# Performance work log

Measured on AMD Instinct MI355X. Metric: run time of the kernel, lower is better.

The kernel has to match this reference:

```python
import math
import jax
import jax.numpy as jnp
from jax import lax
import numpy as np

D_MODEL = 1024
BATCH = 8
SEQ = 4096
DEPTH = 2

GRID_W = 64
CTX_LEN = 256
RMS_EPS = 1e-6
ROPE_THETA = 10000.0
Q_BLOCK = 128

POOL_WINDOWS = (2, 4, 8, 16)
POOL_GROUPS = 4
POOL_WIDTH = 512
POOL_GROUP_DIM = POOL_WIDTH // POOL_GROUPS

DIFF_HEADS = 4
DIFF_QK_DIM = 64
DIFF_V_DIM = 2 * DIFF_QK_DIM
DIFF_QK_WIDTH = 2 * DIFF_HEADS * DIFF_QK_DIM
DIFF_WIDTH = DIFF_HEADS * DIFF_V_DIM

MLA_HEADS = 4
MLA_Q_RANK = 512
MLA_KV_RANK = 256
MLA_NOPE_DIM = 128
MLA_ROPE_DIM = 64
MLA_V_DIM = 128
MLA_WIDTH = MLA_HEADS * MLA_V_DIM

HG_HEADS = 4
HG_K_DIM = 128
HG_V_DIM = 128
HG_QK_WIDTH = HG_HEADS * HG_K_DIM
HG_WIDTH = HG_HEADS * HG_V_DIM
HG_CHUNK = 64

D_FF = 2816
CONV_WIDTH = 3

MIX_WIDTH = POOL_WIDTH + DIFF_WIDTH
EVEN_IN = POOL_WIDTH + 2 * DIFF_QK_WIDTH + DIFF_WIDTH
ODD_IN = MLA_Q_RANK + MLA_KV_RANK + MLA_ROPE_DIM + 3 * HG_QK_WIDTH + 2 * HG_WIDTH
N_EVEN = (DEPTH + 1) // 2
N_ODD = DEPTH // 2


def _rmsnorm(x, g):
    xf = x.astype(jnp.float32)
    y = xf * lax.rsqrt(jnp.mean(xf * xf, axis=-1, keepdims=True) + RMS_EPS)
    return (y * g.astype(jnp.float32)).astype(x.dtype)


def _modulation(cond, w, b):
    m = jax.nn.silu(cond) @ w + b
    m = m.reshape(m.shape[:-1] + (6, 1, D_MODEL))
    return jnp.moveaxis(m, -3, 0)


def _modulate(h, shift, scale):
    return h * (1 + scale) + shift


def _axial_rope_tables(n_tokens, rot_dim, dtype):
    rows = n_tokens // GRID_W
    pos_row = jnp.repeat(jnp.arange(rows), GRID_W)
    pos_col = jnp.tile(jnp.arange(GRID_W), rows)
    axis_dim = rot_dim // 2
    inv_freq = ROPE_THETA ** (-jnp.arange(0, axis_dim, 2, dtype=jnp.float32) / axis_dim)
    ang = jnp.stack([pos_row, pos_col], axis=-1).astype(jnp.float32)[..., None] * inv_freq
    return jnp.cos(ang).astype(dtype), jnp.sin(ang).astype(dtype)


def _apply_axial_rope(x, cos, sin):
    r = x.shape[-1]
    xr = x.reshape(x.shape[:-1] + (2, 2, r // 4))
    bshape = (1, cos.shape[0]) + (1,) * (x.ndim - 3) + (2, r // 4)
    cs = cos.reshape(bshape)
    sn = sin.reshape(bshape)
    x1 = xr[..., 0, :]
    x2 = xr[..., 1, :]
    out = jnp.stack([x1 * cs - x2 * sn, x2 * cs + x1 * sn], axis=-2)
    return out.reshape(x.shape)


def _query_blocks(a):
    b, n = a.shape[:2]
    return jnp.moveaxis(a.reshape((b, n // Q_BLOCK, Q_BLOCK) + a.shape[2:]), 1, 0)


def _merge_blocks(o):
    o = jnp.moveaxis(o, 0, 1)
    return o.reshape((o.shape[0], o.shape[1] * o.shape[2]) + o.shape[3:])


def _multiscale_pool(u):
    b, n, _ = u.shape
    ug = u.reshape(b, n, POOL_GROUPS, POOL_GROUP_DIM).astype(jnp.float32)
    csum = jnp.concatenate([jnp.zeros((b, 1, POOL_GROUPS, POOL_GROUP_DIM), jnp.float32),
                            jnp.cumsum(ug, axis=1)], axis=1)
    half = jnp.array(POOL_WINDOWS, jnp.int32) // 2
    t = jnp.arange(n, dtype=jnp.int32)[:, None]
    lo = jnp.clip(t - half, 0, n)
    hi = jnp.clip(t + half, 0, n)
    grp = jnp.arange(POOL_GROUPS, dtype=jnp.int32)[None, :]
    win_sum = csum[:, hi, grp] - csum[:, lo, grp]
    mean = win_sum / (hi - lo).astype(jnp.float32)[None, :, :, None]
    return (mean - ug).astype(u.dtype)


def _diff_attention(q, k, v, lam):
    scale = DIFF_QK_DIM ** -0.5

    def one(qblk):
        bsz = qblk.shape[0]
        s = jnp.einsum('bqhd,bkhd->bhqk', qblk, k).astype(jnp.float32) * scale
        p = jax.nn.softmax(s, axis=-1).reshape(bsz, DIFF_HEADS, 2, Q_BLOCK, -1)
        a = p[:, :, 0] - lam * p[:, :, 1]
        return jnp.einsum('bhqk,bkhe->bqhe', a.astype(v.dtype), v)

    return _merge_blocks(lax.map(one, _query_blocks(q)))


def _mla_attention(q_nope, q_rope, k_nope, k_rope, v):
    scale = (MLA_NOPE_DIM + MLA_ROPE_DIM) ** -0.5

    def one(blk):
        qn, qr = blk
        s = jnp.einsum('bqhd,bkhd->bhqk', qn, k_nope) + jnp.einsum('bqhr,bkr->bhqk', qr, k_rope)
        p = jax.nn.softmax(s.astype(jnp.float32) * scale, axis=-1)
        return jnp.einsum('bhqk,bkhv->bqhv', p.astype(v.dtype), v)

    return _merge_blocks(lax.map(one, (_query_blocks(q_nope), _query_blocks(q_rope))))


def _hgrn_scan(q, k, v, log_f, s0):
    b, n = q.shape[:2]
    n_chunks = n // HG_CHUNK

    def chunks(a):
        return jnp.moveaxis(a.reshape((b, n_chunks, HG_CHUNK) + a.shape[2:]), 1, 0)

    tri = jnp.tril(jnp.ones((HG_CHUNK, HG_CHUNK), bool))[None, :, :, None, None]

    def step(s, inp):
        qc, kc, vc, gc = inp
        cum = jnp.cumsum(gc, axis=1)
        o_inter = jnp.einsum('bthk,bhkv->bthv', qc * jnp.exp(cum), s)
        rel = jnp.where(tri, cum[:, :, None] - cum[:, None, :], -jnp.inf)
        scores = jnp.einsum('bthk,bshk,btshk->bhts', qc, kc, jnp.exp(rel))
        o_intra = jnp.einsum('bhts,bshv->bthv', scores, vc)
        last = cum[:, -1]
        s_new = jnp.exp(last)[..., None] * s + jnp.einsum(
            'bshk,bshv->bhkv', kc * jnp.exp(last[:, None] - cum), vc)
        return s_new, o_inter + o_intra

    s_fin, o = lax.scan(step, s0, (chunks(q), chunks(k), chunks(v), chunks(log_f)))
    return _merge_blocks(o), s_fin


def _hgrn_direction(q_c, q_l, i_c, i_l, fr_c, fr_l, lb, reverse):
    def gates(fr):
        f = lb + (1.0 - lb) * jax.nn.sigmoid(fr)
        return 1.0 - f, jnp.log(f)

    def orient(a):
        return jnp.flip(a, axis=1) if reverse else a

    k_c, lf_c = gates(fr_c)
    k_l, lf_l = gates(fr_l)
    s0 = jnp.zeros((q_l.shape[0], HG_HEADS, HG_K_DIM, HG_V_DIM), jnp.float32)
    o_c, s_c = _hgrn_scan(orient(q_c), orient(k_c), orient(i_c), orient(lf_c), s0)
    o_l, _ = _hgrn_scan(orient(q_l), orient(k_l), orient(i_l), orient(lf_l), s_c)
    return orient(o_c), orient(o_l)


def _even_mixer(h_c, h_l, w_in, pool_w, pool_scale, lam_vec, subln, w_out, lam_init, cos, sin, need_ctx):
    lam_vec = lam_vec.astype(jnp.float32)
    lam = (jnp.exp(jnp.sum(lam_vec[0] * lam_vec[1])) - jnp.exp(jnp.sum(lam_vec[2] * lam_vec[3]))
           + lam_init)
    split_at = [POOL_WIDTH, POOL_WIDTH + DIFF_QK_WIDTH, POOL_WIDTH + 2 * DIFF_QK_WIDTH]

    def project(h):
        b, n = h.shape[:2]
        u, q, k, v = jnp.split(h @ w_in, split_at, axis=-1)
        return (u, q.reshape(b, n, 2 * DIFF_HEADS, DIFF_QK_DIM), k.reshape(b, n, 2 * DIFF_HEADS, DIFF_QK_DIM),
                v.reshape(b, n, DIFF_HEADS, DIFF_V_DIM))

    def pool_branch(u):
        b, n = u.shape[:2]
        d = _multiscale_pool(u).reshape(b, n, POOL_GROUPS, POOL_GROUP_DIM)
        y = jnp.einsum('blgc,gcd->blgd', d, pool_w).reshape(b, n, POOL_WIDTH)
        return y * pool_scale

    def diff_branch(q, k, v):
        b, n = q.shape[:2]
        o = _diff_attention(q, k, v, lam)
        return (_rmsnorm(o, subln) * (1.0 - lam_init)).reshape(b, n, DIFF_WIDTH)

    u_c, q_c, k_c, v_c = project(h_c)
    u_l, q_l, k_l, v_l = project(h_l)
    q_l = _apply_axial_rope(q_l, cos, sin)
    k_l = _apply_axial_rope(k_l, cos, sin)
    k_all = jnp.concatenate([k_c, k_l], axis=1)
    v_all = jnp.concatenate([v_c, v_l], axis=1)
    y_l = jnp.concatenate([pool_branch(u_l), diff_branch(q_l, k_all, v_all)], axis=-1) @ w_out
    y_c = None
    if need_ctx:
        y_c = jnp.concatenate([pool_branch(u_c), diff_branch(q_c, k_c, v_c)], axis=-1) @ w_out
    return y_c, y_l


def _odd_mixer(h_c, h_l, w_in, q_norm, w_uq, kv_norm, w_ukv, hg_norm, lbs, w_out, cos, sin, need_ctx):
    split_at = np.cumsum([MLA_Q_RANK, MLA_KV_RANK, MLA_ROPE_DIM, HG_QK_WIDTH, HG_QK_WIDTH,
                          HG_QK_WIDTH, HG_WIDTH]).tolist()

    def project(h):
        b, n = h.shape[:2]
        cq, ckv, kr, hq, hf_fwd, hf_bwd, hi, hg = jnp.split(h @ w_in, split_at, axis=-1)
        q = (_rmsnorm(cq, q_norm) @ w_uq).reshape(b, n, MLA_HEADS, MLA_NOPE_DIM + MLA_ROPE_DIM)
        kv = (_rmsnorm(ckv, kv_norm) @ w_ukv).reshape(b, n, MLA_HEADS, MLA_NOPE_DIM + MLA_V_DIM)
        ks = (b, n, HG_HEADS, HG_K_DIM)
        vs = (b, n, HG_HEADS, HG_V_DIM)
        hgrn = (jax.nn.silu(hq).reshape(ks).astype(jnp.float32), hf_fwd.reshape(ks).astype(jnp.float32),
                hf_bwd.reshape(ks).astype(jnp.float32), hi.reshape(vs).astype(jnp.float32), hg.reshape(vs))
        return (q[..., :MLA_NOPE_DIM], q[..., MLA_NOPE_DIM:], kv[..., :MLA_NOPE_DIM],
                kv[..., MLA_NOPE_DIM:], kr, hgrn)

    qn_c, qr_c, kn_c, v_c, kr_c, hg_c = project(h_c)
    qn_l, qr_l, kn_l, v_l, kr_l, hg_l = project(h_l)
    qr_l = _apply_axial_rope(qr_l, cos, sin)
    kr_l = _apply_axial_rope(kr_l, cos, sin)
    mla_l = _mla_attention(qn_l, qr_l, jnp.concatenate([kn_c, kn_l], axis=1),
                           jnp.concatenate([kr_c, kr_l], axis=1), jnp.concatenate([v_c, v_l], axis=1))

    oc_f, ol_f = _hgrn_direction(hg_c[0], hg_l[0], hg_c[3], hg_l[3], hg_c[1], hg_l[1],
                                 lbs[0].reshape(HG_HEADS, HG_K_DIM), False)
    oc_b, ol_b = _hgrn_direction(hg_c[0], hg_l[0], hg_c[3], hg_l[3], hg_c[2], hg_l[2],
                                 lbs[1].reshape(HG_HEADS, HG_K_DIM), True)

    def hgrn_readout(o, gate):
        b, n = gate.shape[:2]
        return (_rmsnorm(o.astype(gate.dtype), hg_norm) * jax.nn.silu(gate)).reshape(b, n, HG_WIDTH)

    def merge(mla, hg_out):
        b, n = mla.shape[:2]
        return jnp.concatenate([mla.reshape(b, n, MLA_WIDTH), hg_out], axis=-1) @ w_out

    y_l = merge(mla_l, hgrn_readout(ol_f + ol_b, hg_l[4]))
    y_c = None
    if need_ctx:
# ... rest of the reference not shown
```

## Files before the change

kernel.hip:

```cpp
#include <hip/hip_runtime.h>
#include <hip/hip_fp16.h>
#include <hip/hip_cooperative_groups.h>
#include <cstdio>
#include <cstdint>
namespace cg = cooperative_groups;

#define DI __device__ __forceinline__
typedef unsigned short u16;
typedef __attribute__((ext_vector_type(8))) short bf16x8;
typedef __attribute__((ext_vector_type(16))) float f32x16;
typedef __attribute__((ext_vector_type(4))) unsigned u32x4;
typedef __attribute__((ext_vector_type(2))) unsigned u32x2;

constexpr int D = 1024, NB = 8, SEQ = 4096, CTX = 256, LT = 4352, M = NB * LT, DFF = 2816;
constexpr float EPS = 1e-6f;
constexpr float LOG2E = 1.4426950408889634f;
constexpr float QS_DIFF = 0.125f * LOG2E;
constexpr float QS_MLA = 0.07216878364870323f * LOG2E;
constexpr int NTHR = 256;

constexpr size_t SZ_WT_OUT = 2ull * 1024 * 1024 * 2;
constexpr size_t SZ_WT_F1 = 5632ull * 1024 * 2;
constexpr size_t SZ_WT_F2 = 1024ull * 2816 * 2;
constexpr size_t SZ_WT_EV = 2048ull * 1024 * 2;
constexpr size_t SZ_WT_OD = 3456ull * 1024 * 2;
constexpr size_t SZ_WT_UQ = 768ull * 512 * 2;
constexpr size_t SZ_WT_UKV = 1024ull * 256 * 2;
constexpr size_t SZ_WT_POOL = 4ull * 128 * 128 * 2;
constexpr size_t SZ_MOD = 2ull * 9 * 6144 * 4;
constexpr size_t SZ_ROPE = 2ull * 1024 * 4;
constexpr size_t SZ_LB = 1024 * 4;
constexpr size_t SZ_LAM = 256;
constexpr size_t SZ_XC = 2048ull * 1024 * 4;
constexpr size_t SZ_H = (size_t)M * 1024 * 2;
constexpr size_t SZ_M512 = (size_t)M * 512 * 2;

constexpr size_t OFF_WT_OUT = 0;
constexpr size_t OFF_WT_F1 = OFF_WT_OUT + SZ_WT_OUT;
constexpr size_t OFF_WT_F2 = OFF_WT_F1 + SZ_WT_F1;
constexpr size_t OFF_WT_EV = OFF_WT_F2 + SZ_WT_F2;
constexpr size_t OFF_WT_OD = OFF_WT_EV + SZ_WT_EV;
constexpr size_t OFF_WT_UQ = OFF_WT_OD + SZ_WT_OD;
constexpr size_t OFF_WT_UKV = OFF_WT_UQ + SZ_WT_UQ;
constexpr size_t OFF_WT_POOL = OFF_WT_UKV + SZ_WT_UKV;
constexpr size_t OFF_MOD = OFF_WT_POOL + SZ_WT_POOL;
constexpr size_t OFF_ROPE = OFF_MOD + SZ_MOD;
constexpr size_t OFF_LB = OFF_ROPE + SZ_ROPE;
constexpr size_t OFF_LAM = OFF_LB + SZ_LB;
constexpr size_t OFF_XC = OFF_LAM + SZ_LAM;
constexpr size_t OFF_H = OFF_XC + SZ_XC;
constexpr size_t OFF_R = OFF_H + SZ_H;
constexpr size_t R_U = 0;
constexpr size_t R_Q0 = R_U + SZ_M512;
constexpr size_t R_K0 = R_Q0 + SZ_M512;
constexpr size_t R_VT0 = R_K0 + SZ_M512;
constexpr size_t R_MIX0 = R_VT0 + SZ_M512;
constexpr size_t R_Y0 = R_MIX0 + SZ_H;
constexpr size_t R_G0 = 0;
constexpr size_t R_MIX1 = 0;
constexpr size_t R_CQ = 0;
constexpr size_t R_CKV = SZ_M512;
constexpr size_t R_KF = SZ_H;
constexpr size_t SZ_KF = 8ull * 4 * LT * 192 * 2;
constexpr size_t R_VT1 = R_KF + SZ_KF;
constexpr size_t R_HQ = R_VT1 + SZ_M512;
constexpr size_t R_LF = R_HQ + SZ_M512;
constexpr size_t R_HI = R_LF + 2 * SZ_M512;
constexpr size_t R_HG = R_HI + SZ_M512;
constexpr size_t R_OH = R_HG + SZ_M512;
constexpr size_t R_END1 = R_OH + 2 * SZ_M512;
constexpr size_t R_Y1 = R_KF;
constexpr size_t SZ_Y = (size_t)M * 1024 * 4;
constexpr size_t R_G1 = R_Y1 + SZ_Y;
constexpr size_t SZ_G = (size_t)M * DFF * 2;
constexpr size_t R_SIZE = (R_G1 + SZ_G > R_END1) ? (R_G1 + SZ_G) : R_END1;
constexpr size_t WS_NEEDED = OFF_R + R_SIZE;
static_assert(R_Y0 + SZ_Y <= R_SIZE, "layer0 region");
static_assert(R_G0 + SZ_G <= R_Y0, "G0 overlap");
static_assert(WS_NEEDED <= 536870912ull, "ws too big");

struct Params {
  const float* in[25];
  float* out;
  char* ws;
  int ph_lo, ph_hi;
};

constexpr int SMEM_BYTES = 73728;
constexpr int LDT = 72;
constexpr int CLD = 132;

DI int otid() { int t = threadIdx.x; asm volatile("" : "+v"(t)); return t; }
DI u16 f2bf(float x) { return __builtin_bit_cast(u16, (__bf16)x); }
DI unsigned pk2(float a, float b) { return (unsigned)f2bf(a) | ((unsigned)f2bf(b) << 16); }
DI float bflo(unsigned u) { return __uint_as_float(u << 16); }
DI float bfhi(unsigned u) { return __uint_as_float(u & 0xffff0000u); }
DI float bf2f(u16 v) { return __uint_as_float(((unsigned)v) << 16); }
DI float h2f(u16 v) { return __half2float(__ushort_as_half(v)); }
DI u16 f2h(float x) { return __half_as_ushort(__float2half(x)); }
DI float siluf(float x) { return x / (1.f + __expf(-x)); }
DI float wave_sum(float v) {
#pragma unroll
  for (int o = 32; o > 0; o >>= 1) v += __shfl_xor(v, o);
  return v;
}
DI u32x4 pack8(const float* v) {
  u32x4 o;
  o[0] = pk2(v[0], v[1]); o[1] = pk2(v[2], v[3]); o[2] = pk2(v[4], v[5]); o[3] = pk2(v[6], v[7]);
  return o;
}
DI int crow(int reg, int h) { return (reg & 3) + 8 * (reg >> 2) + 4 * h; }
#define MFMA32(a, b, c) __builtin_amdgcn_mfma_f32_32x32x16_bf16((a), (b), (c), 0, 0, 0)

struct Bufs {
  char* ws;
#define BUFP(T, name, off) DI T* name##_() const { return (T*)(ws + (off)); }
  BUFP(u16, wt_out, OFF_WT_OUT) BUFP(u16, wt_f1, OFF_WT_F1) BUFP(u16, wt_f2, OFF_WT_F2) BUFP(u16, wt_ev, OFF_WT_EV)
  BUFP(u16, wt_od, OFF_WT_OD) BUFP(u16, wt_uq, OFF_WT_UQ) BUFP(u16, wt_ukv, OFF_WT_UKV) BUFP(u16, wt_pool, OFF_WT_POOL)
  BUFP(float, mod, OFF_MOD) BUFP(float, ropec, OFF_ROPE) BUFP(float, ropes, OFF_ROPE + 4096) BUFP(float, lb, OFF_LB)
  BUFP(float, lam, OFF_LAM) BUFP(float, xc, OFF_XC) BUFP(u16, H, OFF_H)
  BUFP(u16, U, OFF_R + R_U) BUFP(u16, Q0, OFF_R + R_Q0) BUFP(u16, K0, OFF_R + R_K0) BUFP(u16, VT0, OFF_R + R_VT0)
  BUFP(u16, MIX0, OFF_R + R_MIX0) BUFP(float, Y0, OFF_R + R_Y0) BUFP(u16, G0, OFF_R + R_G0)
  BUFP(u16, CQ, OFF_R + R_CQ) BUFP(u16, CKV, OFF_R + R_CKV) BUFP(u16, MIX1, OFF_R + R_MIX1) BUFP(u16, KF, OFF_R + R_KF)
  BUFP(u16, VT1, OFF_R + R_VT1) BUFP(u16, HQ, OFF_R + R_HQ) BUFP(u16, LF, OFF_R + R_LF) BUFP(u16, HI, OFF_R + R_HI)
  BUFP(u16, HG, OFF_R + R_HG) BUFP(u16, OH, OFF_R + R_OH) BUFP(u16, QF, OFF_H) BUFP(float, Y1, OFF_R + R_Y1)
  BUFP(u16, G1, OFF_R + R_G1)
};
DI Bufs make_bufs(char* ws) { Bufs b; b.ws = ws; return b; }

DI void wt_tile(char* smem, const float* __restrict__ src, int ld, int kt, int ncol0, u16* __restrict__ dst, int K,
                int dst_row0, const float* __restrict__ scale) {
  float* t = (float*)smem;
  const int tid = otid(), col = tid & 63, r0 = tid >> 6;
#pragma unroll 4
  for (int i = 0; i < 16; ++i) {
    int row = i * 4 + r0;
    float v = src[(size_t)(kt * 64 + row) * ld + ncol0 + col];
    if (scale) v *= scale[kt * 64 + row];
    t[row * 65 + col] = v;
  }
  __syncthreads();
// ... 92 lines not shown
    float inv = powf(10000.f, -(float)f / 16.f);
    float ang = (float)pos * inv;
    B.ropec_()[i] = cosf(ang);
    B.ropes_()[i] = sinf(ang);
    int dir = i >> 9, ch = i & 511;
    float a0 = p.in[24][(dir * 2 + 0) * 512 + ch], a1 = p.in[24][(dir * 2 + 1) * 512 + ch];
    B.lb_()[i] = 1.f / (1.f + expf(a0 - a1));
  }
  if (tid < 64) {
    const float* L = p.in[16];
    float s1 = wave_sum(L[tid] * L[64 + tid]);
    float s2 = wave_sum(L[128 + tid] * L[192 + tid]);
    if (tid == 0) B.lam_()[0] = expf(s1) - expf(s2) + 0.2f;
  }
  for (int i = tid; i < 64 * 1024 / 8; i += NTHR) {
    u32x4 z = {0u, 0u, 0u, 0u};
    *(u32x4*)(B.wt_od_() + (size_t)3392 * 1024 + i * 8) = z;
  }
}

struct RowInfo { int b, pos, mi; bool lat; };
DI RowInfo row_info(int r) {
  RowInfo ri;
  ri.b = r / LT; ri.pos = r - ri.b * LT; ri.lat = ri.pos >= CTX; ri.mi = ri.lat ? ri.b : 8;
  return ri;
}
DI size_t resid_off(const RowInfo& ri) {
  return ri.lat ? ((size_t)ri.b * SEQ + (ri.pos - CTX)) * 1024 : ((size_t)ri.b * CTX + ri.pos) * 1024;
}

DI void norm_mod_row(const float* __restrict__ x, const float* __restrict__ g, const float* __restrict__ sh,
                     const float* __restrict__ sc, u16* __restrict__ hrow, int lane) {
  float4 v[4];
  float ss = 0.f;
#pragma unroll
  for (int i = 0; i < 4; ++i) {
    v[i] = *(const float4*)(x + i * 256 + lane * 4);
    ss += v[i].x * v[i].x + v[i].y * v[i].y + v[i].z * v[i].z + v[i].w * v[i].w;
  }
  ss = wave_sum(ss);
  const float rstd = rsqrtf(ss * (1.f / 1024.f) + EPS);
#pragma unroll
  for (int i = 0; i < 4; ++i) {
    int c = i * 256 + lane * 4;
    float4 gg = *(const float4*)(g + c), s1 = *(const float4*)(sh + c), s2 = *(const float4*)(sc + c);
    u32x2 o;
    o[0] = pk2(v[i].x * rstd * gg.x * (1.f + s2.x) + s1.x, v[i].y * rstd * gg.y * (1.f + s2.y) + s1.y);
    o[1] = pk2(v[i].z * rstd * gg.z * (1.f + s2.z) + s1.z, v[i].w * rstd * gg.w * (1.f + s2.w) + s1.w);
    *(u32x2*)(hrow + c) = o;
  }
}

template <bool NEXT>
DI void resid_row(const float* __restrict__ y, const float* xs, float* xd, const float* __restrict__ gate,
                  const float* __restrict__ ny, const float* __restrict__ nx, const float* __restrict__ sh,
                  const float* __restrict__ sc, u16* __restrict__ hrow, int lane) {
  float4 v[4];
  float ss = 0.f;
#pragma unroll
  for (int i = 0; i < 4; ++i) {
    v[i] = *(const float4*)(y + i * 256 + lane * 4);
    ss += v[i].x * v[i].x + v[i].y * v[i].y + v[i].z * v[i].z + v[i].w * v[i].w;
  }
  ss = wave_sum(ss);
  const float rstd = rsqrtf(ss * (1.f / 1024.f) + EPS);
  float ss2 = 0.f;
#pragma unroll
  for (int i = 0; i < 4; ++i) {
    int c = i * 256 + lane * 4;
    float4 xv = *(const float4*)(xs + c), gt = *(const float4*)(gate + c), nn = *(const float4*)(ny + c);
    float4 o;
    o.x = xv.x + gt.x * (v[i].x * rstd * nn.x); o.y = xv.y + gt.y * (v[i].y * rstd * nn.y);
    o.z = xv.z + gt.z * (v[i].z * rstd * nn.z); o.w = xv.w + gt.w * (v[i].w * rstd * nn.w);
    *(float4*)(xd + c) = o;
    v[i] = o;
    ss2 += o.x * o.x + o.y * o.y + o.z * o.z + o.w * o.w;
  }
  if (NEXT) {
    ss2 = wave_sum(ss2);
    const float rstd2 = rsqrtf(ss2 * (1.f / 1024.f) + EPS);
#pragma unroll
    for (int i = 0; i < 4; ++i) {
      int c = i * 256 + lane * 4;
      float4 gg = *(const float4*)(nx + c), s1 = *(const float4*)(sh + c), s2 = *(const float4*)(sc + c);
      u32x2 o;
      o[0] = pk2(v[i].x * rstd2 * gg.x * (1.f + s2.x) + s1.x, v[i].y * rstd2 * gg.y * (1.f + s2.y) + s1.y);
      o[1] = pk2(v[i].z * rstd2 * gg.z * (1.f + s2.z) + s1.z, v[i].w * rstd2 * gg.w * (1.f + s2.w) + s1.w);
      *(u32x2*)(hrow + c) = o;
    }
  }
}

enum { EPI_F32 = 0, EPI_IN0, EPI_IN1, EPI_FFN1, EPI_UQ, EPI_UKV, EPI_POOL };

struct EpiArgs {
  float* outf;
  int layer;
  int seg_lo, seg_hi;
  int aux;
};

DI void mma_ktile(const u16* As, const u16* Bs, f32x16 (&acc)[2][2], int wm, int wn, int r, int h) {
#pragma unroll
  for (int ks = 0; ks < 4; ++ks) {
    bf16x8 a[2], b[2];
#pragma unroll
    for (int i = 0; i < 2; ++i) a[i] = *(const bf16x8*)(As + (wm * 64 + i * 32 + r) * LDT + ks * 16 + h * 8);
#pragma unroll
    for (int j = 0; j < 2; ++j) b[j] = *(const bf16x8*)(Bs + (wn * 64 + j * 32 + r) * LDT + ks * 16 + h * 8);
#pragma unroll
    for (int i = 0; i < 2; ++i)
#pragma unroll
      for (int j = 0; j < 2; ++j) acc[i][j] = MFMA32(a[i], b[j], acc[i][j]);
  }
}

DI void acc_to_lds(float* Ct, f32x16 (&acc)[2][2], int wm, int wn, int r, int h) {
#pragma unroll
  for (int i = 0; i < 2; ++i)
#pragma unroll
    for (int j = 0; j < 2; ++j)
#pragma unroll
      for (int g = 0; g < 16; ++g)
        Ct[(wm * 64 + i * 32 + crow(g, h)) * CLD + wn * 64 + j * 32 + r] = acc[i][j][g];
}

DI void rope8(float* v, const float* Ct_row, int cc8, int d, int n, const Bufs& B) {
  const int axis = d >> 5, pa = axis ? (n & 63) : (n >> 6), f0 = d & 15;
  const bool first = (d & 16) == 0;
  const int pc = first ? cc8 + 16 : cc8 - 16;
  const float4 c0 = *(const float4*)(B.ropec_() + pa * 16 + f0), c1 = *(const float4*)(B.ropec_() + pa * 16 + f0 + 4);
  const float4 s0 = *(const float4*)(B.ropes_() + pa * 16 + f0), s1 = *(const float4*)(B.ropes_() + pa * 16 + f0 + 4);
  const float4 x0 = *(const float4*)(Ct_row + pc), x1 = *(const float4*)(Ct_row + pc + 4);
  const float cs[8] = {c0.x, c0.y, c0.z, c0.w, c1.x, c1.y, c1.z, c1.w};
  const float sn[8] = {s0.x, s0.y, s0.z, s0.w, s1.x, s1.y, s1.z, s1.w};
  const float xp[8] = {x0.x, x0.y, x0.z, x0.w, x1.x, x1.y, x1.z, x1.w};
#pragma unroll
  for (int e = 0; e < 8; ++e) v[e] = first ? v[e] * cs[e] - xp[e] * sn[e] : v[e] * cs[e] + xp[e] * sn[e];
}

DI void ld8(float* v, const float* src) {
  const float4 a = *(const float4*)src, b = *(const float4*)(src + 4);
  v[0] = a.x; v[1] = a.y; v[2] = a.z; v[3] = a.w; v[4] = b.x; v[5] = b.y; v[6] = b.z; v[7] = b.w;
}

template <int EPI>
DI void epilogue(const Params& p, const Bufs& B, const float* Ct, const float* rowss, int rowbase, int n0,
                 const EpiArgs& ea) {
  const int tid = otid();
  if (EPI == EPI_F32) {
#pragma unroll 1
    for (int it = 0; it < 8; ++it) {
      int id = it * 256 + tid, i = id >> 4, cc = id & 15;
      float4 v0 = *(const float4*)(Ct + i * CLD + cc * 8), v1 = *(const float4*)(Ct + i * CLD + cc * 8 + 4);
      float* o = ea.outf + (size_t)(rowbase + i) * 1024 + n0 + cc * 8;
      *(float4*)o = v0; *(float4*)(o + 4) = v1;
    }
  } else if (EPI == EPI_POOL) {
#pragma unroll 1
    for (int it = 0; it < 8; ++it) {
      int id = it * 256 + tid, i = id >> 4, cc = id & 15;
      float v[8];
#pragma unroll
      for (int e = 0; e < 8; ++e) v[e] = Ct[i * CLD + cc * 8 + e] * p.in[15][ea.aux * 128 + cc * 8 + e];
      *(u32x4*)(B.MIX0_() + (size_t)(rowbase + i) * 1024 + ea.aux * 128 + cc * 8) = pack8(v);
    }
  } else if (EPI == EPI_IN0) {
    const int seg = n0 >> 9, b = rowbase / LT, pos0 = rowbase - b * LT;
    if (seg == 3) {
#pragma unroll 1
      for (int it = 0; it < 8; ++it) {
        int id = it * 256 + tid, c = id & 127, rc = id >> 7;
        float v[8];
#pragma unroll
        for (int e = 0; e < 8; ++e) v[e] = Ct[(rc * 8 + e) * CLD + c];
        int hc = n0 - 1536 + c, vh = hc >> 7, dv = hc & 127;
        *(u32x4*)(B.VT0_() + ((size_t)(b * 4 + vh) * 128 + dv) * LT + pos0 + rc * 8) = pack8(v);
      }
    } else {
#pragma unroll 1
      for (int it = 0; it < 8; ++it) {
        int id = it * 256 + tid, i = id >> 4, cc = id & 15;
        float v[8];
        ld8(v, Ct + i * CLD + cc * 8);
        if (seg == 0) {
          *(u32x4*)(B.U_() + (size_t)(rowbase + i) * 512 + n0 + cc * 8) = pack8(v);
        } else {
          int hc = n0 - 512 * seg + cc * 8, head = hc >> 6, d = hc & 63, pos = pos0 + i;
          if (pos >= CTX) rope8(v, Ct + i * CLD, cc * 8, d, pos - CTX, B);
          if (seg == 1) {
#pragma unroll
            for (int e = 0; e < 8; ++e) v[e] *= QS_DIFF;
          }
          u16* dst = (seg == 1 ? B.Q0_() : B.K0_()) + ((size_t)(b * 8 + head) * LT + pos) * 64 + d;
          *(u32x4*)dst = pack8(v);
        }
      }
    }
  } else if (EPI == EPI_IN1) {
    const int b = rowbase / LT, pos0 = rowbase - b * LT;
#pragma unroll 1
    for (int it = 0; it < 8; ++it) {
      int id = it * 256 + tid, i = id >> 4, cc = id & 15;
      int gc = n0 + cc * 8, pos = pos0 + i;
      size_t grow = (size_t)(rowbase + i);
      float v[8];
      ld8(v, Ct + i * CLD + cc * 8);
      if (gc < 512) {
        *(u32x4*)(B.CQ_() + grow * 512 + gc) = pack8(v);
// ... 246 lines not shown
  const int nt = nk / KT;
  int kgo[KPT], klo[KPT], vgo[VPT], vlo[VPT];
#pragma unroll
  for (int it = 0; it < KPT; ++it) {
    int c = it * 256 + tid, key = c / KCH, kc = c - key * KCH;
    int rho = (key & ~12) | ((key & 4) << 1) | ((key & 8) >> 1);
    kgo[it] = key * DQK + kc * 8;
    klo[it] = rho * KLD + kc * 8;
  }
#pragma unroll
  for (int it = 0; it < VPT; ++it) {
    int c = it * 256 + tid, dv = c / VCH, kc = c - dv * VCH;
    vgo[it] = dv * LT + kc * 8;
    vlo[it] = dv * VLD + kc * 8;
  }
#pragma unroll
  for (int it = 0; it < KPT; ++it) rk[it] = *(const u32x4*)(Kg + kgo[it]);
#pragma unroll
  for (int it = 0; it < VPT; ++it) rv[it] = *(const u32x4*)(VTg + vgo[it]);
  for (int t = 0; t < nt; ++t) {
    __syncthreads();
#pragma unroll
    for (int it = 0; it < KPT; ++it) *(u32x4*)(Ks + klo[it]) = rk[it];
#pragma unroll
    for (int it = 0; it < VPT; ++it) *(u32x4*)(Vs + vlo[it]) = rv[it];
    __syncthreads();
    if (t + 1 < nt) {
      const u16* Kn = Kg + (size_t)(t + 1) * KT * DQK;
      const u16* Vn = VTg + (t + 1) * KT;
#pragma unroll
      for (int it = 0; it < KPT; ++it) rk[it] = *(const u32x4*)(Kn + kgo[it]);
#pragma unroll
      for (int it = 0; it < VPT; ++it) rv[it] = *(const u32x4*)(Vn + vgo[it]);
    }
    f32x16 S[KB];
#pragma unroll
    for (int kb = 0; kb < KB; ++kb) {
#pragma unroll
      for (int g = 0; g < 16; ++g) S[kb][g] = 0.f;
#pragma unroll
      for (int ks = 0; ks < NKS; ++ks) {
        bf16x8 a = *(const bf16x8*)(Ks + (kb * 32 + r) * KLD + ks * 16 + h * 8);
        S[kb] = MFMA32(a, qf[ks], S[kb]);
      }
    }
    float mx = -1e30f;
#pragma unroll
    for (int kb = 0; kb < KB; ++kb)
#pragma unroll
      for (int g = 0; g < 16; ++g) mx = fmaxf(mx, S[kb][g]);
    mx = fmaxf(mx, __shfl_xor(mx, 32));
    const float mn = fmaxf(m, mx);
    const float alpha = __builtin_amdgcn_exp2f(m - mn);
    m = mn;
    float ps = 0.f;
#pragma unroll
    for (int kb = 0; kb < KB; ++kb)
#pragma unroll
      for (int g = 0; g < 16; ++g) {
        float pv = __builtin_amdgcn_exp2f(S[kb][g] - mn);
        S[kb][g] = pv;
        ps += pv;
      }
    l = l * alpha + ps;
#pragma unroll
    for (int dvb = 0; dvb < 4; ++dvb)
#pragma unroll
      for (int g = 0; g < 16; ++g) O[dvb][g] *= alpha;
    bf16x8 pf[KB][2];
#pragma unroll
    for (int kb = 0; kb < KB; ++kb)
#pragma unroll
      for (int s = 0; s < 2; ++s) {
        u32x4 o;
#pragma unroll
        for (int q = 0; q < 4; ++q) o[q] = pk2(S[kb][8 * s + 2 * q], S[kb][8 * s + 2 * q + 1]);
        pf[kb][s] = __builtin_bit_cast(bf16x8, o);
      }
#pragma unroll
    for (int dvb = 0; dvb < 4; ++dvb) {
#pragma unroll
      for (int kb = 0; kb < KB; ++kb)
#pragma unroll
        for (int s = 0; s < 2; ++s) {
          bf16x8 a = *(const bf16x8*)(Vs + (dvb * 32 + r) * VLD + kb * 32 + s * 16 + h * 8);
          O[dvb] = MFMA32(a, pf[kb][s], O[dvb]);
        }
      if (dvb & 1) asm volatile("" ::: "memory");
    }
  }
  l_out = l + __shfl_xor(l, 32);
}

DI void diff_attn_item(char* smem, const Params& p, const Bufs& B, int b, int vh, int pos0, int nk) {
  const int tid = otid(), lane = tid & 63, wid = tid >> 6, r = lane & 31, h = lane >> 5;
  f32x16 O[4];
  unsigned* Okl = (unsigned*)(smem + 40960);
  const float lam = B.lam_()[0];
  const u16* VT = B.VT0_() + (size_t)(b * 4 + vh) * 128 * LT;
  float ss = 0.f;
#pragma unroll
  for (int e = 0; e < 2; ++e) {
    const int head = 2 * vh + e;
    const u16* Q = B.Q0_() + ((size_t)(b * 8 + head) * LT + pos0) * 64;
    const u16* K = B.K0_() + (size_t)(b * 8 + head) * LT * 64;
    float l;
    attn_pass<64, 64>(smem, Q, K, VT, nk, O, l);
    const float inv = 1.f / l;
    if (e == 0) {
#pragma unroll
      for (int dvb = 0; dvb < 4; ++dvb)
#pragma unroll
        for (int q = 0; q < 8; ++q) Okl[(dvb * 8 + q) * 256 + tid] = pk2(O[dvb][2 * q] * inv, O[dvb][2 * q + 1] * inv);
    } else {
#pragma unroll
      for (int dvb = 0; dvb < 4; ++dvb)
#pragma unroll
        for (int q = 0; q < 8; ++q) {
          unsigned o0 = Okl[(dvb * 8 + q) * 256 + tid];
          float a0 = bflo(o0) - lam * (O[dvb][2 * q] * inv), a1 = bfhi(o0) - lam * (O[dvb][2 * q + 1] * inv);
          O[dvb][2 * q] = a0; O[dvb][2 * q + 1] = a1;
// ... 220 lines not shown
DI int lat_rowbase(int rt) { return (rt >> 5) * LT + CTX + (rt & 31) * 128; }

DI void run_phase(int ph, const Params& p, const Bufs& B, char* smem) {
  const int bid = blockIdx.x, nb = gridDim.x, tid = otid(), lane = tid & 63, wid = tid >> 6;
  switch (ph) {
    case 0: {
      const int n = NW_P0 + 192 + 1;
      for (int it = bid; it < n; it += nb) {
        if (it < NW_P0) prep_weight_item(smem, p, B, it);
        else if (it < NW_P0 + 192) mod_gemv_item(smem, p, B, it - NW_P0);
        else tables_item(p, B);
      }
    } break;
    case 1: {
      for (int it = bid; it < M / 32; it += nb) {
        for (int rr = 0; rr < 8; ++rr) {
          int row = it * 32 + rr * 4 + wid;
          RowInfo ri = row_info(row);
          const float* x = (ri.lat ? p.in[0] : p.in[2]) + resid_off(ri);
          const float* md = B.mod_() + (size_t)(0 * 9 + ri.mi) * 6144;
          norm_mod_row(x, p.in[6] + 0, md, md + 1024, B.H_() + (size_t)row * 1024, lane);
        }
      }
    } break;
    case 2: {
      const int n = 272 * 16;
      EpiArgs ea{};
      TileIter ti(272, 16);
      for (int rt, nt; ti.next(rt, nt);) {
        gemm_tile<EPI_IN0, false>(smem, p, B, B.H_(), 1024, rt * 128, 0, M, B.wt_ev_(), 1024, nt * 128, ea);
      }
    } break;
    case 3: {
      const int n_lat = 8 * 4 * 32, n_ctx = 8 * 4 * 2, n_pool = 272 * 4;
      for (int it = bid; it < n_lat; it += nb) {
        int b = it >> 7, vh = (it >> 5) & 3, qt = it & 31;
        diff_attn_item(smem, p, B, b, vh, CTX + qt * 128, LT);
      }
      for (int it = nb - 1 - bid; it < n_ctx; it += nb) {
        int b = it >> 3, vh = (it >> 1) & 3, qt = it & 1;
        diff_attn_item(smem, p, B, b, vh, qt * 128, CTX);
      }
      for (int it = nb - 1 - bid; it < n_pool; it += nb) pool_tile(smem, p, B, it >> 2, it & 3);
    } break;
    case 4: {
      EpiArgs ea{}; ea.outf = B.Y0_();
      TileIter ti(272, 8);
      for (int rt, nt; ti.next(rt, nt);) {
        gemm_tile<EPI_F32, false>(smem, p, B, B.MIX0_(), 1024, rt * 128, 0, M, B.wt_out_(), 1024, nt * 128, ea);
      }
    } break;
    case 5: case 8: {
      const bool first = (ph == 5);
      const float* Yb = B.Y0_();
      for (int it = bid; it < M / 32; it += nb) {
        for (int rr = 0; rr < 8; ++rr) {
          int row = it * 32 + rr * 4 + wid;
          RowInfo ri = row_info(row);
          size_t ro = resid_off(ri);
          const float* md0 = B.mod_() + (size_t)(0 * 9 + ri.mi) * 6144;
          const float* md1 = B.mod_() + (size_t)(1 * 9 + ri.mi) * 6144;
          float* xd = (ri.lat ? p.out : B.xc_()) + ro;
          if (first) {
            const float* xs = (ri.lat ? p.in[0] : p.in[2]) + ro;
            resid_row<true>(Yb + (size_t)row * 1024, xs, xd, md0 + 2 * 1024, p.in[6] + 1 * 1024, p.in[6] + 2 * 1024,
                            md0 + 3 * 1024, md0 + 4 * 1024, B.H_() + (size_t)row * 1024, lane);
          } else {
            resid_row<true>(Yb + (size_t)row * 1024, xd, xd, md0 + 5 * 1024, p.in[6] + 3 * 1024,
                            p.in[6] + 4 * 1024 + 0, md1, md1 + 1024, B.H_() + (size_t)row * 1024, lane);
          }
        }
      }
    } break;
    case 6: {
      const int n = 288 * 44;
      TileIter ti(288, 44);
      for (int rtile, nt; ti.next(rtile, nt);) {
        int b = rtile / 36, jj = rtile - b * 36;
        EpiArgs ea{}; ea.layer = 0;
        int j;
        if (jj < 3) { ea.seg_lo = b * LT; ea.seg_hi = b * LT + CTX; j = jj; }
        else { ea.seg_lo = b * LT + CTX; ea.seg_hi = (b + 1) * LT; j = jj - 3; }
        gemm_tile<EPI_FFN1, false>(smem, p, B, B.H_(), 1024, ea.seg_lo + 126 * j - 1, ea.seg_lo, ea.seg_hi, B.wt_f1_(), 1024,
                                   nt * 128, ea);
      }
    } break;
    case 7: {
      EpiArgs ea{}; ea.outf = B.Y0_();
      TileIter ti(272, 8);
      for (int rt, nt; ti.next(rt, nt);) {
        gemm_tile<EPI_F32, false>(smem, p, B, B.G0_(), DFF, rt * 128, 0, M, B.wt_f2_(), DFF, nt * 128, ea);
      }
    } break;
    case 9: {
      const int n = 272 * 27;
      EpiArgs ea{};
      TileIter ti(272, 27);
      for (int rt, nt; ti.next(rt, nt);) {
        gemm_tile<EPI_IN1, false>(smem, p, B, B.H_(), 1024, rt * 128, 0, M, B.wt_od_(), 1024, nt * 128, ea);
      }
    } break;
    case 10: {
      const int n_q = 256 * 6, n_kv = 272 * 8;
      EpiArgs ea{};
      TileIter tq(256, 6);
      for (int rt, nt; tq.next(rt, nt);) {
        gemm_tile<EPI_UQ, true>(smem, p, B, B.CQ_(), 512, lat_rowbase(rt), 0, M, B.wt_uq_(), 512, nt * 128, ea);
      }
      TileIter tk(272, 8);
      for (int rt, nt; tk.next(rt, nt);) {
        gemm_tile<EPI_UKV, true>(smem, p, B, B.CKV_(), 256, rt * 128, 0, M, B.wt_ukv_(), 256, nt * 128, ea);
      }
      for (int it = nb - 1 - bid; it < NW_FFN; it += nb) ffn_weight_item(smem, p, B, 1, it);
    } break;
    case 11: {
      const int n_h = 64, n_a = 8 * 4 * 32;
      for (int it = bid; it < n_h; it += nb) hgrn_item(smem, B, it >> 3, (it >> 1) & 3, it & 1);
      for (int it = nb - 1 - bid; it < n_a; it += nb) mla_attn_item(smem, B, it >> 7, (it >> 5) & 3, it & 31);
    } break;
    case 12: {
      const int n = NB * SEQ * 4 / 4;
      for (int it = bid; it < n; it += nb) {
        int j = it * 4 + wid, rl = j >> 2, hd = j & 3;
        int grow = (rl >> 12) * LT + CTX + (rl & 4095);
        hgrn_readout_row(p, B, grow, hd, lane);
      }
    } break;
    case 13: {
      EpiArgs ea{}; ea.outf = B.Y1_();
      TileIter ti(256, 8);
      for (int rt, nt; ti.next(rt, nt);) {
        gemm_tile<EPI_F32, false>(smem, p, B, B.MIX1_(), 1024, lat_rowbase(rt), 0, M, B.wt_out_() + 1024 * 1024, 1024,
                                  nt * 128, ea);
      }
    } break;
    case 14: case 17: {
      const bool first = (ph == 14);
      for (int it = bid; it < NB * SEQ / 32; it += nb) {
        for (int rr = 0; rr < 8; ++rr) {
          int rl = it * 32 + rr * 4 + wid;
          int bb = rl >> 12, row = bb * LT + CTX + (rl & 4095);
          float* xd = p.out + (size_t)rl * 1024;
          const float* md1 = B.mod_() + (size_t)(1 * 9 + bb) * 6144;
          const float* ng = p.in[6] + 4 * 1024;
          if (first)
            resid_row<true>(B.Y1_() + (size_t)row * 1024, xd, xd, md1 + 2 * 1024, ng + 1 * 1024, ng + 2 * 1024,
                            md1 + 3 * 1024, md1 + 4 * 1024, B.H_() + (size_t)row * 1024, lane);
          else
            resid_row<false>(B.Y1_() + (size_t)row * 1024, xd, xd, md1 + 5 * 1024, ng + 3 * 1024, nullptr, nullptr, nullptr,
                             nullptr, lane);
        }
      }
    } break;
    case 15: {
      const int n = 264 * 44;
      TileIter ti(264, 44);
      for (int rtile, nt; ti.next(rtile, nt);) {
        int b = rtile / 33, j = rtile - b * 33;
        EpiArgs ea{}; ea.layer = 1; ea.seg_lo = b * LT + CTX; ea.seg_hi = (b + 1) * LT;
        gemm_tile<EPI_FFN1, false>(smem, p, B, B.H_(), 1024, ea.seg_lo + 126 * j - 1, ea.seg_lo, ea.seg_hi, B.wt_f1_(), 1024,
                                   nt * 128, ea);
      }
    } break;
    case 16: {
      EpiArgs ea{}; ea.outf = B.Y1_();
      TileIter ti(256, 8);
      for (int rt, nt; ti.next(rt, nt);) {
        gemm_tile<EPI_F32, false>(smem, p, B, B.G1_(), DFF, lat_rowbase(rt), 0, M, B.wt_f2_(), DFF, nt * 128, ea);
      }
    } break;
    default: break;
  }
}

DI void grid_bar(unsigned* ctr, unsigned target) {
  asm volatile("s_waitcnt vmcnt(0)" ::: "memory");
  __syncthreads();
  if (threadIdx.x == 0) {
    __builtin_amdgcn_fence(__ATOMIC_RELEASE, "agent");
    asm volatile("s_waitcnt vmcnt(0)" ::: "memory");
    __hip_atomic_fetch_add(ctr, 1u, __ATOMIC_RELAXED, __HIP_MEMORY_SCOPE_AGENT);
    while (__hip_atomic_load(ctr, __ATOMIC_RELAXED, __HIP_MEMORY_SCOPE_AGENT) < target) __builtin_amdgcn_s_sleep(2);
    __builtin_amdgcn_fence(__ATOMIC_ACQUIRE, "agent");
    asm volatile("s_waitcnt vmcnt(0)" ::: "memory");
  }
  __syncthreads();
}
#define RUNPH(k)                                                                       \
  if (p.ph_lo <= (k) && (k) < p.ph_hi) {                                               \
    run_phase((k), p, B, smem);                                                        \
    if ((k) + 1 < p.ph_hi) {                                                           \
      if ((k) == 0) cg::this_grid().sync();                                            \
      else grid_bar((unsigned*)(p.ws + OFF_LAM + 128), (unsigned)(k) * gridDim.x);     \
    }                                                                                  \
  }
__global__ void __launch_bounds__(NTHR, 2) fwd_megakernel(Params p) {
  extern __shared__ __attribute__((aligned(16))) char smem[];
  const Bufs B = make_bufs(p.ws);
  RUNPH(0) RUNPH(1) RUNPH(2) RUNPH(3) RUNPH(4) RUNPH(5) RUNPH(6) RUNPH(7) RUNPH(8)
  RUNPH(9) RUNPH(10) RUNPH(11) RUNPH(12) RUNPH(13) RUNPH(14) RUNPH(15) RUNPH(16) RUNPH(17)
}

constexpr bool ONE_LAUNCH = true;

extern "C" void kernel_launch(void* const* d_in, const int* in_sizes, int n_in, void* d_out, int out_size, void* d_ws,
                              size_t ws_size, hipStream_t stream) {
  static int grid_blocks = 0;
  if (!grid_blocks) {
    int dev = 0, cus = 0, per_cu = 0;
    hipGetDevice(&dev);
    hipDeviceGetAttribute(&cus, hipDeviceAttributeMultiprocessorCount, dev);
    hipFuncSetAttribute((const void*)fwd_megakernel, hipFuncAttributeMaxDynamicSharedMemorySize, SMEM_BYTES);
    hipOccupancyMaxActiveBlocksPerMultiprocessor(&per_cu, fwd_megakernel, NTHR, SMEM_BYTES);
    if (per_cu < 1) per_cu = 1;
    if (per_cu > 2) per_cu = 2;
    grid_blocks = cus * per_cu;
  }
  if (ws_size < WS_NEEDED) {
    fprintf(stderr, "workspace too small: %zu < %zu\n", ws_size, (size_t)WS_NEEDED);
    return;
  }
  Params p{};
  for (int i = 0; i < 25; ++i) p.in[i] = (const float*)d_in[i];
  p.out = (float*)d_out;
  p.ws = (char*)d_ws;
  if (ONE_LAUNCH) {
    p.ph_lo = 0; p.ph_hi = NPHASE;
    hipMemsetAsync((char*)d_ws + OFF_LAM + 128, 0, 64, stream);
    void* args[] = {&p};
    hipError_t e = hipLaunchCooperativeKernel((const void*)fwd_megakernel, dim3(grid_blocks), dim3(NTHR), args,
                                              SMEM_BYTES, stream);
    if (e != hipSuccess) fprintf(stderr, "cooperative launch failed: %s (grid %d)\n", hipGetErrorString(e), grid_blocks);
  } else {
    for (int ph = 0; ph < NPHASE; ++ph) {
      p.ph_lo = ph; p.ph_hi = ph + 1;
      hipLaunchKernelGGL(fwd_megakernel, dim3(grid_blocks), dim3(NTHR), SMEM_BYTES, stream, p);
    }
  }
}
```

Before: 6.054 ms.

## Add hierarchical XCD grid barrier, store FFN-down output as bf16, skip rescale

Replaces the flat atomic grid barrier with a two-level barrier that first synchronises blocks within each XCD and then across XCDs, aiming to reduce contention on one global counter. The FFN down-projection output Y1 is now written as bf16 instead of fp32 and read back as bf16 in the residual step, halving that buffer's traffic at some precision cost. The attention online-softmax skips the O rescale when no lane's running max changed. The barrier adds timeout and spin-cap logic and extra workspace and shared-memory state.

```diff
diff --git a/kernel.hip b/kernel.hip
--- a/kernel.hip
+++ b/kernel.hip
@@ -30,7 +30,7 @@
 constexpr size_t SZ_MOD = 2ull * 9 * 6144 * 4;
 constexpr size_t SZ_ROPE = 2ull * 1024 * 4;
 constexpr size_t SZ_LB = 1024 * 4;
-constexpr size_t SZ_LAM = 256;
+constexpr size_t SZ_LAM = 256 + 16384;
 constexpr size_t SZ_XC = 2048ull * 1024 * 4;
 constexpr size_t SZ_H = (size_t)M * 1024 * 2;
 constexpr size_t SZ_M512 = (size_t)M * 512 * 2;
@@ -86,7 +86,8 @@
   int ph_lo, ph_hi;
 };
 
-constexpr int SMEM_BYTES = 73728;
+constexpr int SMEM_MAIN = 73728;
+constexpr int SMEM_BYTES = SMEM_MAIN + 16;
 constexpr int LDT = 72;
 constexpr int CLD = 132;
 
@@ -285,14 +286,15 @@
 }
 
 template <bool NEXT>
-DI void resid_row(const float* __restrict__ y, const float* xs, float* xd, const float* __restrict__ gate,
+DI void resid_row(const u16* __restrict__ y, const float* xs, float* xd, const float* __restrict__ gate,
                   const float* __restrict__ ny, const float* __restrict__ nx, const float* __restrict__ sh,
                   const float* __restrict__ sc, u16* __restrict__ hrow, int lane) {
   float4 v[4];
   float ss = 0.f;
 #pragma unroll
   for (int i = 0; i < 4; ++i) {
-    v[i] = *(const float4*)(y + i * 256 + lane * 4);
+    u32x2 yy = *(const u32x2*)(y + i * 256 + lane * 4);
+    v[i].x = bflo(yy[0]); v[i].y = bfhi(yy[0]); v[i].z = bflo(yy[1]); v[i].w = bfhi(yy[1]);
     ss += v[i].x * v[i].x + v[i].y * v[i].y + v[i].z * v[i].z + v[i].w * v[i].w;
   }
   ss = wave_sum(ss);
@@ -385,9 +387,9 @@
 #pragma unroll 1
     for (int it = 0; it < 8; ++it) {
       int id = it * 256 + tid, i = id >> 4, cc = id & 15;
-      float4 v0 = *(const float4*)(Ct + i * CLD + cc * 8), v1 = *(const float4*)(Ct + i * CLD + cc * 8 + 4);
-      float* o = ea.outf + (size_t)(rowbase + i) * 1024 + n0 + cc * 8;
-      *(float4*)o = v0; *(float4*)(o + 4) = v1;
+      float v[8];
+      ld8(v, Ct + i * CLD + cc * 8);
+      *(u32x4*)((u16*)ea.outf + (size_t)(rowbase + i) * 1024 + n0 + cc * 8) = pack8(v);
     }
   } else if (EPI == EPI_POOL) {
 #pragma unroll 1
@@ -740,6 +742,7 @@
     mx = fmaxf(mx, __shfl_xor(mx, 32));
     const float mn = fmaxf(m, mx);
     const float alpha = __builtin_amdgcn_exp2f(m - mn);
+    const bool chg = __any(mn > m);
     m = mn;
     float ps = 0.f;
 #pragma unroll
@@ -751,10 +754,12 @@
         ps += pv;
       }
     l = l * alpha + ps;
-#pragma unroll
-    for (int dvb = 0; dvb < 4; ++dvb)
-#pragma unroll
-      for (int g = 0; g < 16; ++g) O[dvb][g] *= alpha;
+    if (chg) {
+#pragma unroll
+      for (int dvb = 0; dvb < 4; ++dvb)
+#pragma unroll
+        for (int g = 0; g < 16; ++g) O[dvb][g] *= alpha;
+    }
     bf16x8 pf[KB][2];
 #pragma unroll
     for (int kb = 0; kb < KB; ++kb)
@@ -1081,7 +1086,7 @@
     } break;
     case 5: case 8: {
       const bool first = (ph == 5);
-      const float* Yb = B.Y0_();
+      const u16* Yb = (const u16*)B.Y0_();
       for (int it = bid; it < M / 32; it += nb) {
         for (int rr = 0; rr < 8; ++rr) {
           int row = it * 32 + rr * 4 + wid;
@@ -1173,10 +1178,10 @@
           const float* md1 = B.mod_() + (size_t)(1 * 9 + bb) * 6144;
           const float* ng = p.in[6] + 4 * 1024;
           if (first)
-            resid_row<true>(B.Y1_() + (size_t)row * 1024, xd, xd, md1 + 2 * 1024, ng + 1 * 1024, ng + 2 * 1024,
+            resid_row<true>((const u16*)B.Y1_() + (size_t)row * 1024, xd, xd, md1 + 2 * 1024, ng + 1 * 1024, ng + 2 * 1024,
                             md1 + 3 * 1024, md1 + 4 * 1024, B.H_() + (size_t)row * 1024, lane);
           else
-            resid_row<false>(B.Y1_() + (size_t)row * 1024, xd, xd, md1 + 5 * 1024, ng + 3 * 1024, nullptr, nullptr, nullptr,
+            resid_row<false>((const u16*)B.Y1_() + (size_t)row * 1024, xd, xd, md1 + 5 * 1024, ng + 3 * 1024, nullptr, nullptr, nullptr,
                              nullptr, lane);
         }
       }
@@ -1202,16 +1207,64 @@
   }
 }
 
-DI void grid_bar(unsigned* ctr, unsigned target) {
+#define XB_TMO      128
+#define XB_XCNT(j)  (256  + 64 * (j))
+#define XB_XSUB(j)  (1280 + 64 * (j))
+#define XB_XGEN(j)  (2304 + 64 * (j))
+#define XB_TOP      3328
+#define XB_TOPGEN   3392
+#define XCD_BAR_WORDS 3456
+#define XB_SPIN_CAP (1u << 18)
+#define LAS __attribute__((address_space(3)))
+DI unsigned xb_ld(unsigned* p) { return __hip_atomic_load(p, __ATOMIC_RELAXED, __HIP_MEMORY_SCOPE_AGENT); }
+DI unsigned xb_add(unsigned* p, unsigned v) { return __hip_atomic_fetch_add(p, v, __ATOMIC_RELAXED, __HIP_MEMORY_SCOPE_AGENT); }
+DI unsigned xb_xcc_id() { return (unsigned)__builtin_amdgcn_s_getreg((3 << 11) | 20) & 0xFu; }
+#define XB_SPIN(cond, bar) do { unsigned _sp = 0; while (cond) { __builtin_amdgcn_s_sleep(1); \
+    if ((++_sp & 255u) == 0u) { if (xb_ld(&(bar)[XB_TMO])) break; if (_sp > XB_SPIN_CAP) { atomicAdd(&(bar)[XB_TMO], 1u); break; } } } } while (0)
+struct XcdBarrier { unsigned* bar; unsigned x; volatile LAS unsigned* st; };
+DI XcdBarrier xcd_barrier_post(unsigned* bar, volatile LAS unsigned* st) {
+  XcdBarrier b; b.bar = bar; b.x = xb_xcc_id(); b.st = st;
+  if (threadIdx.x == 0) (void)xb_add(&bar[XB_XCNT(b.x)], 1u);
+  return b;
+}
+DI void xcd_barrier_complete(unsigned* bar, unsigned x, unsigned& nloc, unsigned& nx) {
+  const unsigned G = gridDim.x * gridDim.y * gridDim.z;
+  unsigned sum, cnt, mine, sp = 0u;
+  for (;;) {
+    sum = 0u; cnt = 0u; mine = 0u;
+#pragma unroll
+    for (unsigned j = 0; j < 16; ++j) { const unsigned c = xb_ld(&bar[XB_XCNT(j)]); sum += c; cnt += (c > 0u) ? 1u : 0u; mine = (j == x) ? c : mine; }
+    if (sum == G) break;
+    __builtin_amdgcn_s_sleep(1);
+    if ((++sp & 255u) == 0u) { if (xb_ld(&bar[XB_TMO])) break; if (sp > XB_SPIN_CAP) { atomicAdd(&bar[XB_TMO], 1u); break; } }
+  }
+  nloc = mine > 0u ? mine : 1u; nx = cnt > 0u ? cnt : 1u;
+}
+DI void xcd_barrier(const XcdBarrier& b) {
   asm volatile("s_waitcnt vmcnt(0)" ::: "memory");
   __syncthreads();
   if (threadIdx.x == 0) {
-    __builtin_amdgcn_fence(__ATOMIC_RELEASE, "agent");
-    asm volatile("s_waitcnt vmcnt(0)" ::: "memory");
-    __hip_atomic_fetch_add(ctr, 1u, __ATOMIC_RELAXED, __HIP_MEMORY_SCOPE_AGENT);
-    while (__hip_atomic_load(ctr, __ATOMIC_RELAXED, __HIP_MEMORY_SCOPE_AGENT) < target) __builtin_amdgcn_s_sleep(2);
-    __builtin_amdgcn_fence(__ATOMIC_ACQUIRE, "agent");
-    asm volatile("s_waitcnt vmcnt(0)" ::: "memory");
+    unsigned* bar = b.bar;
+    __builtin_amdgcn_s_waitcnt(0);
+    unsigned nloc = b.st[0], nx = b.st[1];
+    if (nloc == 0u) { xcd_barrier_complete(bar, b.x, nloc, nx); b.st[0] = nloc; b.st[1] = nx; }
+    const unsigned old = xb_add(&bar[XB_XSUB(b.x)], 1u);
+    const unsigned gen = old / nloc;
+    if (old + 1u == (gen + 1u) * nloc) {
+      __builtin_amdgcn_fence(__ATOMIC_RELEASE, "agent");
+      asm volatile("s_waitcnt vmcnt(0)" ::: "memory");
+      const unsigned og = xb_add(&bar[XB_TOP], 1u);
+      const unsigned tg = og / nx;
+      if (og + 1u == (tg + 1u) * nx) xb_add(&bar[XB_TOPGEN], 1u);
+      else XB_SPIN(xb_ld(&bar[XB_TOPGEN]) == tg, bar);
+      __builtin_amdgcn_fence(__ATOMIC_ACQUIRE, "agent");
+      xb_add(&bar[XB_XGEN(b.x)], 1u);
+      asm volatile("s_waitcnt vmcnt(0)" ::: "memory");
+    } else {
+      XB_SPIN(xb_ld(&bar[XB_XGEN(b.x)]) == gen, bar);
+      __builtin_amdgcn_fence(__ATOMIC_ACQUIRE, "agent");
+      asm volatile("s_waitcnt vmcnt(0)" ::: "memory");
+    }
   }
   __syncthreads();
 }
@@ -1220,12 +1273,16 @@
     run_phase((k), p, B, smem);                                                        \
     if ((k) + 1 < p.ph_hi) {                                                           \
       if ((k) == 0) cg::this_grid().sync();                                            \
-      else grid_bar((unsigned*)(p.ws + OFF_LAM + 128), (unsigned)(k) * gridDim.x);     \
+      else xcd_barrier(xb);                                                            \
     }                                                                                  \
   }
 __global__ void __launch_bounds__(NTHR, 2) fwd_megakernel(Params p) {
   extern __shared__ __attribute__((aligned(16))) char smem[];
   const Bufs B = make_bufs(p.ws);
+  volatile LAS unsigned* xst = (volatile LAS unsigned*)(smem + SMEM_MAIN);
+  if (threadIdx.x == 0) { xst[0] = 0u; xst[1] = 0u; xst[2] = 0u; xst[3] = 0u; }
+  __syncthreads();
+  const XcdBarrier xb = xcd_barrier_post((unsigned*)(p.ws + OFF_LAM + 256), xst);
   RUNPH(0) RUNPH(1) RUNPH(2) RUNPH(3) RUNPH(4) RUNPH(5) RUNPH(6) RUNPH(7) RUNPH(8)
   RUNPH(9) RUNPH(10) RUNPH(11) RUNPH(12) RUNPH(13) RUNPH(14) RUNPH(15) RUNPH(16) RUNPH(17)
 }
@@ -1255,7 +1312,7 @@
   p.ws = (char*)d_ws;
   if (ONE_LAUNCH) {
     p.ph_lo = 0; p.ph_hi = NPHASE;
-    hipMemsetAsync((char*)d_ws + OFF_LAM + 128, 0, 64, stream);
+    hipMemsetAsync((char*)d_ws + OFF_LAM + 256, 0, XCD_BAR_WORDS * 4, stream);
     void* args[] = {&p};
     hipError_t e = hipLaunchCooperativeKernel((const void*)fwd_megakernel, dim3(grid_blocks), dim3(NTHR), args,
                                               SMEM_BYTES, stream);
```

Result: faster. 5.485 ms (-9.4%).
